# Performance work log

Measured on AMD Instinct MI355X. Metric: run time of the kernel, lower is better.

## Reference

```python
import jax, jax.numpy as jnp
from jax import lax

D_MODEL = 1024
BATCH = 2
SEQ = 8192
DEPTH = 2

CTX_LEN = 256
GRID_W = 64
ROPE_THETA = 10000.0
NORM_EPS = 1e-6

RET_HEADS = 4
RET_DK = 32
RET_DV = 64
RET_CHUNK = 128
RET_WIDTH = RET_HEADS * RET_DV
MLA_HEADS = 8
MLA_Q_RANK = 384
MLA_KV_RANK = 256
MLA_NOPE = 64
MLA_ROPE = 32
MLA_DV = 64
MLA_SCALE = (MLA_NOPE + MLA_ROPE) ** -0.5
ATTN_BLOCK = 128
MLA_WIDTH = MLA_HEADS * MLA_DV
POOL_WINDOWS = (2, 4, 8, 16)
POOL_GROUP = 64
POOL_WIDTH = 4 * POOL_GROUP

MIX_WIDTH = RET_WIDTH + MLA_WIDTH + POOL_WIDTH
IN_SECTIONS = (RET_HEADS * RET_DK, RET_HEADS * RET_DK, RET_WIDTH, RET_WIDTH,
               MLA_Q_RANK, MLA_KV_RANK, MLA_ROPE, POOL_WIDTH)
IN_WIDTH = 2 * RET_HEADS * RET_DK + 2 * RET_WIDTH + MLA_Q_RANK + MLA_KV_RANK + MLA_ROPE + POOL_WIDTH

D_FF = 2816
CONV_WIDTH = 3


def rms_norm(x, g):
    xf = x.astype(jnp.float32)
    y = xf * lax.rsqrt(jnp.mean(xf * xf, axis=-1, keepdims=True) + NORM_EPS)
    return (y * g.astype(jnp.float32)).astype(x.dtype)


def modulate(h, shift, scale):
    return h * (1.0 + scale) + shift


def split_in_proj(p):
    offs = []
    acc = 0
    for s in IN_SECTIONS[:-1]:
        acc += s
        offs.append(acc)
    return jnp.split(p, offs, axis=-1)


def split_heads(t, n_heads):
    B, T, _ = t.shape
    return t.reshape(B, T, n_heads, -1).transpose(0, 2, 1, 3)


def merge_heads(t):
    B, H, T, d = t.shape
    return t.transpose(0, 2, 1, 3).reshape(B, T, H * d)


def axial_rope_tables(rows, rot_dim):
    row = jnp.repeat(jnp.arange(rows, dtype=jnp.float32), GRID_W)
    col = jnp.tile(jnp.arange(GRID_W, dtype=jnp.float32), rows)
    n_freq = rot_dim // 4
    inv = ROPE_THETA ** (-jnp.arange(n_freq, dtype=jnp.float32) / n_freq)
    ang = jnp.concatenate([row[:, None] * inv, col[:, None] * inv], axis=-1)
    return jnp.cos(ang), jnp.sin(ang)


def apply_rope(x, cos, sin):
    xf = x.astype(jnp.float32)
    h = xf.shape[-1] // 2
    x1, x2 = xf[..., :h], xf[..., h:]
    return jnp.concatenate([x1 * cos - x2 * sin, x2 * cos + x1 * sin], axis=-1).astype(x.dtype)


def retention_chunkwise(q, k, v, log_g, s0, include_diag):
    B, H, T, _ = q.shape
    dv = v.shape[-1]
    n = T // RET_CHUNK
    idx = jnp.arange(RET_CHUNK, dtype=jnp.float32)
    diff = idx[:, None] - idx[None, :]
    mask = diff >= (0.0 if include_diag else 1.0)
    dmat = jnp.where(mask, jnp.exp(log_g[:, None, None] * jnp.maximum(diff, 0.0)), 0.0)
    q_dec = jnp.exp(log_g[:, None] * (idx + 1.0))[:, :, None]
    k_dec = jnp.exp(log_g[:, None] * (RET_CHUNK - 1.0 - idx))[:, :, None]
    c_dec = jnp.exp(log_g * RET_CHUNK)[:, None, None]

    def chunks(t):
        return jnp.moveaxis(t.reshape(B, H, n, RET_CHUNK, t.shape[-1]), 2, 0)

    def step(s, inp):
        qi, ki, vi = inp
        a = jnp.einsum('bhqd,bhkd->bhqk', qi, ki) * dmat
        o = jnp.einsum('bhqk,bhkv->bhqv', a, vi) + jnp.einsum('bhqd,bhdv->bhqv', qi * q_dec, s)
        s = s * c_dec + jnp.einsum('bhkd,bhkv->bhdv', ki * k_dec, vi)
        return s, o

    _, o = lax.scan(step, s0, (chunks(q), chunks(k), chunks(v)))
    return jnp.moveaxis(o, 0, 2).reshape(B, H, T, dv)


def retention_mixer(lat, ctx, decay_f, decay_b, cos, sin, with_ctx_out):
    log_gf = jax.nn.log_sigmoid(decay_f.astype(jnp.float32))
    log_gb = jax.nn.log_sigmoid(decay_b.astype(jnp.float32))

    def ret_q(q, rotate):
        q = split_heads(q, RET_HEADS).astype(jnp.float32)
        return apply_rope(q, cos, sin) if rotate else q

    def ret_kv(k, v, rotate):
        k = split_heads(k, RET_HEADS).astype(jnp.float32) * (RET_DK ** -0.5)
        if rotate:
            k = apply_rope(k, cos, sin)
        return k, split_heads(v, RET_HEADS).astype(jnp.float32)

    def bidir(q, k, v, s_f, s_b):
        fwd = retention_chunkwise(q, k, v, log_gf, s_f, True)
        bwd = retention_chunkwise(jnp.flip(q, 2), jnp.flip(k, 2), jnp.flip(v, 2), log_gb, s_b, False)
        return fwd + jnp.flip(bwd, 2)

    def finish(o, g):
        o = o * lax.rsqrt(jnp.mean(o * o, axis=-1, keepdims=True) + NORM_EPS)
        return (merge_heads(o) * jax.nn.silu(g.astype(jnp.float32))).astype(g.dtype)

    kc, vc = ret_kv(ctx[1], ctx[2], False)
    tc = kc.shape[2]
    m = jnp.arange(tc, dtype=jnp.float32)
    s_f = jnp.einsum('bhmd,bhme->bhde', kc * jnp.exp(log_gf[:, None] * (tc - 1.0 - m))[:, :, None], vc)
    s_b = jnp.einsum('bhmd,bhme->bhde', kc * jnp.exp(log_gb[:, None] * m)[:, :, None], vc)

    ql = ret_q(lat[0], True)
    kl, vl = ret_kv(lat[1], lat[2], True)
    y_lat = finish(bidir(ql, kl, vl, s_f, s_b), lat[3])
    y_ctx = None
    if with_ctx_out:
        z = jnp.zeros_like(s_f)
        y_ctx = finish(bidir(ret_q(ctx[0], False), kc, vc, z, z), ctx[3])
    return y_lat, y_ctx


def mla_attend(qn, qr, kn, kr, v):
    s = jnp.einsum('bhqd,bhkd->bhqk', qn, kn) + jnp.einsum('bhqr,bkr->bhqk', qr, kr)
    p = jax.nn.softmax(s.astype(jnp.float32) * MLA_SCALE, axis=-1)
    return jnp.einsum('bhqk,bhkd->bhqd', p.astype(v.dtype), v)


def mla_mixer(lat, ctx, q_norm_g, w_uq, kv_norm_g, w_ukv, cos, sin, with_ctx_out):

    def queries(cq, rotate):
        B, T, _ = cq.shape
        q = (rms_norm(cq, q_norm_g) @ w_uq).reshape(B, T, MLA_HEADS, MLA_NOPE + MLA_ROPE).transpose(0, 2, 1, 3)
        qn, qr = q[..., :MLA_NOPE], q[..., MLA_NOPE:]
        return qn, (apply_rope(qr, cos, sin) if rotate else qr)

    def keys_values(ckv, kr, rotate):
        B, T, _ = ckv.shape
        kv = (rms_norm(ckv, kv_norm_g) @ w_ukv).reshape(B, T, MLA_HEADS, MLA_NOPE + MLA_DV).transpose(0, 2, 1, 3)
        kr = apply_rope(kr, cos, sin) if rotate else kr
        return kv[..., :MLA_NOPE], kr, kv[..., MLA_NOPE:]

    kn_c, kr_c, v_c = keys_values(ctx[1], ctx[2], False)
    kn_l, kr_l, v_l = keys_values(lat[1], lat[2], True)
    kn = jnp.concatenate([kn_c, kn_l], axis=2)
    kr = jnp.concatenate([kr_c, kr_l], axis=1)
    v = jnp.concatenate([v_c, v_l], axis=2)

    qn, qr = queries(lat[0], True)
    B, H, T, _ = qn.shape
    nb = T // ATTN_BLOCK

    def blocks(t):
        return jnp.moveaxis(t.reshape(B, H, nb, ATTN_BLOCK, t.shape[-1]), 2, 0)

    o = lax.map(lambda qb: mla_attend(qb[0], qb[1], kn, kr, v), (blocks(qn), blocks(qr)))
    y_lat = merge_heads(jnp.moveaxis(o, 0, 2).reshape(B, H, T, MLA_DV))
    y_ctx = None
    if with_ctx_out:
        qn_c, qr_c = queries(ctx[0], False)
        y_ctx = merge_heads(mla_attend(qn_c, qr_c, kn_c, kr_c, v_c))
    return y_lat, y_ctx


def pool_mixer(x, pool_w, pool_scale):
    B, T, _ = x.shape
    xf = x.astype(jnp.float32)
    cs = jnp.pad(jnp.cumsum(xf, axis=1), ((0, 0), (1, 0), (0, 0)))
    t = jnp.arange(T)
    parts = []
    for gi, w in enumerate(POOL_WINDOWS):
        sl = slice(gi * POOL_GROUP, (gi + 1) * POOL_GROUP)
        lo = jnp.clip(t - w // 2, 0, T)
        hi = jnp.clip(t + w - w // 2, 0, T)
        csg = cs[:, :, sl]
        mean = (csg[:, hi] - csg[:, lo]) / (hi - lo).astype(jnp.float32)[None, :, None]
        parts.append(mean - xf[:, :, sl])
    d = jnp.stack(parts, axis=2)
    y = jnp.einsum('btgc,gcd->btgd', d, pool_w.astype(jnp.float32)).reshape(B, T, POOL_WIDTH)
    return (y * pool_scale.astype(jnp.float32)).astype(x.dtype)


def conv_ffn(h, w_up, conv_w, conv_b, w_down):
    u = h @ w_up
    up = jnp.pad(u, ((0, 0), (1, 1), (0, 0)))
    u = up[:, :-2] * conv_w[0] + up[:, 1:-1] * conv_w[1] + up[:, 2:] * conv_w[2] + conv_b
    a, b = jnp.split(u, 2, axis=-1)
    return (jax.nn.silu(a) * b) @ w_down


def trunk_layer(x, xc, mod, mod_c, norm1_g, w_in, ret_decay_f, ret_decay_b, mla_q_norm_g, w_uq,
                mla_kv_norm_g, w_ukv, pool_w, pool_scale, w_out, norm2_g, w_up, conv_w, conv_b, w_down,
                cos_r, sin_r, cos_m, sin_m, with_ctx_out):
    sh1, sc1, g1, sh2, sc2, g2 = jnp.split(mod, 6, axis=-1)
    sh1c, sc1c, g1c, sh2c, sc2c, g2c = jnp.split(mod_c, 6, axis=-1)
    p = split_in_proj(modulate(rms_norm(x, norm1_g), sh1, sc1) @ w_in)
    pc = split_in_proj(modulate(rms_norm(xc, norm1_g), sh1c, sc1c) @ w_in)

    y_ret, y_ret_c = retention_mixer((p[0], p[1], p[2], p[3]), (pc[0], pc[1], pc[2], pc[3]),
                                     ret_decay_f, ret_decay_b, cos_r, sin_r, with_ctx_out)
    y_mla, y_mla_c = mla_mixer((p[4], p[5], p[6]), (pc[4], pc[5], pc[6]), mla_q_norm_g, w_uq,
                               mla_kv_norm_g, w_ukv, cos_m, sin_m, with_ctx_out)
    y_pool = pool_mixer(p[7], pool_w, pool_scale)

    x = x + g1 * (jnp.concatenate([y_ret, y_mla, y_pool], axis=-1) @ w_out)
    x = x + g2 * conv_ffn(modulate(rms_norm(x, norm2_g), sh2, sc2), w_up, conv_w, conv_b, w_down)
    if with_ctx_out:
        y_pool_c = pool_mixer(pc[7], pool_w, pool_scale)
        xc = xc + g1c * (jnp.concatenate([y_ret_c, y_mla_c, y_pool_c], axis=-1) @ w_out)
        xc = xc + g2c * conv_ffn(modulate(rms_norm(xc, norm2_g), sh2c, sc2c), w_up, conv_w, conv_b, w_down)
    return x, xc


def setup_inputs(seed: int = 0) -> dict:
    key = jax.random.key(seed)
    ks = jax.random.split(key, 24)
    f32 = jnp.float32
    L = DEPTH

    def nrm(k, shape, scale):
        return jax.random.normal(k, shape, f32) * scale

    def gain(k, shape):
        return 1.0 + 0.02 * jax.random.normal(k, shape, f32)

    heads = jnp.arange(RET_HEADS, dtype=f32)
    decay_logit = jnp.log(jnp.exp2(5.0 + heads) - 1.0)
    return {
        'x': nrm(ks[0], (BATCH, SEQ, D_MODEL), 1.0),
        'c': nrm(ks[1], (BATCH, D_MODEL), 1.0),
        'ctx': nrm(ks[2], (BATCH, CTX_LEN, D_MODEL), 1.0),
        'c_ctx': nrm(ks[3], (D_MODEL,), 1.0),
        'w_mod': nrm(ks[4], (L, D_MODEL, 6 * D_MODEL), 0.5 * D_MODEL ** -0.5),
        'b_mod': nrm(ks[5], (L, 6 * D_MODEL), 0.01),
        'norm1_g': gain(ks[6], (L, D_MODEL)),
        'w_in': nrm(ks[7], (L, D_MODEL, IN_WIDTH), D_MODEL ** -0.5),
        'ret_decay_f': decay_logit + nrm(ks[8], (L, RET_HEADS), 0.1),
        'ret_decay_b': decay_logit + nrm(ks[9], (L, RET_HEADS), 0.1),
        'mla_q_norm_g': gain(ks[10], (L, MLA_Q_RANK)),
        'w_uq': nrm(ks[11], (L, MLA_Q_RANK, MLA_HEADS * (MLA_NOPE + MLA_ROPE)), MLA_Q_RANK ** -0.5),
        'mla_kv_norm_g': gain(ks[12], (L, MLA_KV_RANK)),
# ... rest of the reference not shown
```

## Files before the change

kernel.hip:

```cpp
#include <hip/hip_runtime.h>
#include <hip/hip_cooperative_groups.h>
#include <cstdio>
#include <cstdint>
namespace cg = cooperative_groups;

#ifndef MK_MULTI
#define MK_MULTI 0
#endif

namespace pg8 {
#define PG8_LAS __attribute__((address_space(3)))
typedef unsigned short bf16_t;
typedef short bf16x8 __attribute__((ext_vector_type(8)));
typedef float f32x4 __attribute__((ext_vector_type(4)));
typedef unsigned u32x4 __attribute__((ext_vector_type(4)));
constexpr int BM = 256, BK = 64, HALF = 128, HTB = HALF * BK * 2  , STAGE_BYTES = 8 * HTB, NXCD = 8, WGM = 8;

__host__ __device__ __forceinline__ int lds_byte(int r, int c) { const int st = (r >> 4) * 2 + (c >> 5), rr = r & 15, cc = c & 31, ob = rr * 64 + cc * 2; return st * 1024 + (ob ^ (((ob >> 9) & 1) << 5)); }
__host__ __device__ __forceinline__ void stage_rc(int b, int& R, int& C) { const int st = b / 1024, sb = b % 1024, swz = sb ^ (((sb >> 9) & 1) << 5); R = (st >> 1) * 16 + swz / 64; C = (st & 1) * 32 + (swz % 64) / 2; }
__host__ __device__ __forceinline__ int perm32(int rho) { const int n = rho >> 4, i = rho & 15; return 8 * (i >> 2) + 4 * n + (i & 3); }

struct Unit { int pm, pn; };
struct Gemm { const bf16_t* A; const bf16_t* Bt; int M, N, K, lda, ldb; };

// ... 92 lines not shown
            f32x4 wa[3], wb[3];
#pragma unroll
            for (int k = 0; k < 3; ++k) { wa[k] = *(const f32x4*)(cw + k * 5632 + ch0); wb[k] = *(const f32x4*)(cw + k * 5632 + 2816 + ch0); }
            const f32x4 ba = *(const f32x4*)(cb + ch0), bb = *(const f32x4*)(cb + 2816 + ch0);
#pragma unroll
            for (int ai = 0; ai < 2; ++ai) { const int g = 2 * ai + wr;
                f32x4 bu[2], bd[2];
#pragma unroll
                for (int bj = 0; bj < 2; ++bj) { const int col = bj * HALF + cb0 + n * 16; const f32x4 zz = {0.f, 0.f, 0.f, 0.f};
                    bu[bj] = g > 0 ? *(const PG8_LAS f32x4*)(LAST + (g - 1) * 256 + col) : zz; bd[bj] = g < 3 ? *(const PG8_LAS f32x4*)(FIRST + (g + 1) * 256 + col) : zz; }
#pragma unroll
                for (int m = 0; m < 4; ++m) { float o[4];
#pragma unroll
                    for (int e = 0; e < 4; ++e) { float up[2], dn[2];
#pragma unroll
                        for (int bj = 0; bj < 2; ++bj) { const float cur = acc[ai][bj][m][n][e];
                            float x = dpp0<0x111>(cur);
                            if (m > 0) x += dpp0<0x10F>(acc[ai][bj][m - 1][n][e]); else x += (fr == 0 ? bu[bj][e] : 0.f);
                            float y = dpp0<0x101>(cur);
                            if (m < 3) y += dpp0<0x11F>(acc[ai][bj][m + 1][n][e]); else y += (fr == 15 ? bd[bj][e] : 0.f);
                            up[bj] = x; dn[bj] = y; }
                        const float ua = wa[0][e] * up[0] + wa[1][e] * acc[ai][0][m][n][e] + wa[2][e] * dn[0] + ba[e];
                        const float ub = wb[0][e] * up[1] + wb[1][e] * acc[ai][1][m][n][e] + wb[2][e] * dn[1] + bb[e];
                        o[e] = ua / (1.0f + __expf(-ua)) * ub; }
                    typedef unsigned u32x2 __attribute__((ext_vector_type(2))); u32x2 w; w.x = cvt_pk_bf16(o[0], o[1]); w.y = cvt_pk_bf16(o[2], o[3]);
                    *(u32x2*)(ACT + (size_t)(u.pm * BM + ai * HALF + wr * 64 + m * 16 + fr) * 2816 + ch0) = w; } } }
    }
};

template <class Epi, class Sched, bool ALIGN_EPI = false, bool SP2 = false>
__device__ __forceinline__ void gemm_phase(PG8_LAS unsigned char* lds, const Gemm g, const Sched& S, const Epi& E) {
    int tid = threadIdx.x; asm volatile("" : "+v"(tid));
    const int wid = __builtin_amdgcn_readfirstlane(tid >> 6), lane = tid & 63, wr = wid >> 2, wc = wid & 3, fr = lane & 15, fq = lane >> 4;
    int K = g.K; asm volatile("" : "+s"(K));
    const int nt = K / BK;
    unsigned voffA[2], voffB[2];
#pragma unroll
    for (int i = 0; i < 2; ++i) { int R, C; stage_rc(tid * 16 + i * 8192, R, C); const int Rb = Epi::PERM ? ((R & ~31) + perm32(R & 31)) : R;
        voffA[i] = (unsigned)(R * g.lda + C) * 2u; voffB[i] = (unsigned)(Rb * g.ldb + C) * 2u; }
    const size_t kstep = (size_t)(BK * 2);
    const size_t hstepA = (size_t)HALF * g.lda * 2, hstepB = (size_t)HALF * g.ldb * 2;
    const size_t tstepA = 2 * hstepA, tstepB = 2 * hstepB;
    const unsigned ldsw = (unsigned)wid * 1024u;
    const int aoff = lds_byte(wr * 64 + fr, fq * 8), boff = lds_byte(wc * 32 + fr, fq * 8);
#define PG8_SA(b, h) (((b) * 2 + (h)) * HTB)
#define PG8_SB(b, h) ((4 + (b) * 2 + (h)) * HTB)
#define PG8_STAGE(bufoff, gbase, voff) do { _Pragma("unroll") for (int _i = 0; _i < 2; ++_i) \
// ... 117 lines not shown
constexpr int LDS_BYTES = 147456;
constexpr size_t OFF_X = 0, OFF_HN = 69206016, OFF_W = 103809024, OFF_MOD = 152174592, OFF_ROPE = 152436736, OFF_OV = 153485312;
constexpr size_t OV_Q = 0, OV_KN = 25952256, OV_VT = 43253760, OV_SLOC = 60555264, OV_SIN = 69206016, OV_U = 0;
constexpr size_t OFF_PART = 250100224;
constexpr size_t OFF_EDGE = 258488832;
constexpr size_t WS_NEED = OFF_EDGE + 5947392;
constexpr size_t W_IN = 0, W_UQ = 1835008, W_KN = 2129920, W_V = 2260992, W_OUT = 2392064, W_UP = 3440640, W_DN = 9207808, W_LAYER = 12091392;

struct Params {
    const float *x, *c, *ctx, *c_ctx, *w_mod, *b_mod, *norm1_g, *w_in, *ret_decay_f, *ret_decay_b, *mla_q_norm_g, *w_uq, *mla_kv_norm_g, *w_ukv,
        *pool_w, *pool_scale, *w_out, *norm2_g, *w_up, *conv_w, *conv_b, *w_down, *final_norm_g;
    float* out; unsigned char* ws; int ph_lo, ph_hi;
};

DEV int otid() { int t = threadIdx.x; asm volatile("" : "+v"(t)); return t; }
DEV float bf2f(unsigned short x) { return __uint_as_float((unsigned)x << 16); }
DEV unsigned f2bf(float f) { unsigned u = __float_as_uint(f); return (u + 0x7fffu + ((u >> 16) & 1u)) >> 16; }
DEV unsigned pk2(float lo, float hi) { return f2bf(lo) | (f2bf(hi) << 16); }
DEV float wave_sum(float v) {
#pragma unroll
    for (int o = 1; o < 64; o <<= 1) v += __shfl_xor(v, o);
    return v;
}
DEV float siluf(float x) { return x / (1.0f + __expf(-x)); }
DEV int crow(int r, int hi) { return (r & 3) + 8 * (r >> 2) + 4 * hi; }
DEV bf16x8 pack8(float a0, float a1, float a2, float a3, float a4, float a5, float a6, float a7) {
    u32x4 w; w.x = pg8::cvt_pk_bf16(a0, a1); w.y = pg8::cvt_pk_bf16(a2, a3); w.z = pg8::cvt_pk_bf16(a4, a5); w.w = pg8::cvt_pk_bf16(a6, a7);
    return __builtin_bit_cast(bf16x8, w);
}
DEV int row_mi(int r) { const int b = r / RB; const int s = r - b * RB; return s < NCTX ? 2 : b; }

DEV void transpose_item(const float* W, int K, int Nsrc, bf16_t* WT, int n0, int cs, int k0, float* scr, int lane) {
#pragma unroll
    for (int i = 0; i < 32; ++i) { const int kk = 2 * i + (lane >> 5); scr[kk * 33 + (lane & 31)] = cs >= 0 ? W[(size_t)(k0 + kk) * Nsrc + cs + (lane & 31)] : 0.f; }
    asm volatile("s_waitcnt lgkmcnt(0)" ::: "memory");
    const int c = lane & 7;
#pragma unroll
    for (int j = 0; j < 4; ++j) { const int n = (lane >> 3) + 8 * j; const float* s = scr + (8 * c) * 33 + n;
        u32x4 o; o.x = pk2(s[0 * 33], s[1 * 33]); o.y = pk2(s[2 * 33], s[3 * 33]); o.z = pk2(s[4 * 33], s[5 * 33]); o.w = pk2(s[6 * 33], s[7 * 33]);
        *(u32x4*)(WT + (size_t)(n0 + n) * K + k0 + 8 * c) = o; }
    asm volatile("s_waitcnt lgkmcnt(0)" ::: "memory");
}
DEV int map_in(int n0) { return n0 < 1440 ? n0 : (n0 < INW ? -2 : -1); }
DEV int map_kn(int n0) { return (n0 >> 6) * 128 + (n0 & 63); }
DEV int map_v(int n0) { return (n0 >> 6) * 128 + 64 + (n0 & 63); }
DEV int map_up(int n0) { const int pn = n0 >> 8, w = n0 & 255; return w < 128 ? 128 * pn + w : DFF + 128 * pn + (w - 128); }

// ... 112 lines not shown

DEV void phase_pool(const Params& p) {
    const int tid = otid(); const bf16_t* P = (const bf16_t*)p.out; bf16_t* MIX = (bf16_t*)(p.ws + OFF_HN);
    for (int idx = blockIdx.x * NWG_T + tid; idx < R * 32; idx += gridDim.x * NWG_T) { const int r = idx >> 5, cg = idx & 31; const int half = 1 << (cg >> 3);
        const int b = r / RB, s = r - b * RB; const int seq0 = s < NCTX ? b * RB : b * RB + NCTX; const int T = s < NCTX ? NCTX : TL; const int t = r - seq0;
        const int lo = max(t - half, 0), hi = min(t + half, T); float sum[8];
#pragma unroll
        for (int j = 0; j < 8; ++j) sum[j] = 0.f;
        const bf16_t* base = P + (size_t)seq0 * INW + 1440 + cg * 8;
        { bf16x8 wv[16]; const bf16x8 zz = {0, 0, 0, 0, 0, 0, 0, 0};
#pragma unroll
          for (int k = 0; k < 16; ++k) { const int tt = t - 8 + k; wv[k] = (tt >= lo && tt < hi) ? *(const bf16x8*)(base + (size_t)tt * INW) : zz; }
#pragma unroll
          for (int k = 0; k < 16; ++k)
#pragma unroll
              for (int j = 0; j < 8; ++j) sum[j] += bf2f((unsigned short)wv[k][j]); }
        const bf16x8 me = *(const bf16x8*)(base + (size_t)t * INW); const float ic = 1.0f / (float)(hi - lo); float o[8];
#pragma unroll
        for (int j = 0; j < 8; ++j) o[j] = sum[j] * ic - bf2f((unsigned short)me[j]);
        *(bf16x8*)(MIX + (size_t)r * 1024 + 768 + cg * 8) = pack8(o[0], o[1], o[2], o[3], o[4], o[5], o[6], o[7]); }
}

DEV float log2_sigmoid(float d) { return -log1pf(__expf(-d)) * 1.4426950408889634f; }
DEV void states_item(const Params& p, int l, unsigned char* lds, int it) {
    const int tid = otid(); const bf16_t* P = (const bf16_t*)p.out; const f32x2* rope = (const f32x2*)(p.ws + OFF_ROPE);
    float* SLOC = (float*)(p.ws + OFF_OV + OV_SLOC);
    const int gc = it >> 2, h = it & 3;
    bf16_t* kk = (bf16_t*)lds;
    bf16_t* vv = kk + 128 * 32;
    float* dec = (float*)(vv + 128 * 64);
    const int cb = gc % 66; const bool lat = cb >= 2; const int t0 = (cb - 2) * 128; const int r0 = gc * 128;
    if (tid < 256) { const int dir = tid >> 7, idx = tid & 127;
        const float lg = log2_sigmoid((dir == 0 ? p.ret_decay_f : p.ret_decay_b)[l * 4 + h]); dec[tid] = exp2f(lg * (dir == 0 ? (float)(127 - idx) : (float)idx)); }
    else { const int task = tid - 256; const int tok = task >> 1, c = task & 1;
        const bf16_t* src = P + (size_t)(r0 + tok) * INW + 128 + h * 32 + 8 * c; const bf16x8 lo = *(const bf16x8*)src, hi = *(const bf16x8*)(src + 16);
        float o1[8], o2[8];
#pragma unroll
        for (int j = 0; j < 8; ++j) { float x1 = bf2f((unsigned short)lo[j]), x2 = bf2f((unsigned short)hi[j]);
            if (lat) { const f32x2 cs = rope[(t0 + tok) * 16 + 8 * c + j]; const float y1 = x1 * cs.x - x2 * cs.y, y2 = x2 * cs.x + x1 * cs.y; x1 = y1; x2 = y2; }
            o1[j] = x1 * 0.17677669529663687f; o2[j] = x2 * 0.17677669529663687f; }
        bf16_t* dst = kk + tok * 32 + 8 * c;
        *(bf16x8*)dst = pack8(o1[0], o1[1], o1[2], o1[3], o1[4], o1[5], o1[6], o1[7]); *(bf16x8*)(dst + 16) = pack8(o2[0], o2[1], o2[2], o2[3], o2[4], o2[5], o2[6], o2[7]); }
    for (int task = tid; task < 1024; task += NWG_T) { const int tok = task >> 3, ch = task & 7; *(u32x4*)(vv + tok * 64 + ch * 8) = *(const u32x4*)(P + (size_t)(r0 + tok) * INW + 256 + h * 64 + ch * 8); }
    __syncthreads();
    { const int d = tid >> 4, dvg = tid & 15; float af[4], ab[4];
#pragma unroll
      for (int j = 0; j < 4; ++j) { af[j] = 0.f; ab[j] = 0.f; }
#pragma unroll 4
      for (int i = 0; i < 128; ++i) { const float kv = bf2f(kk[i * 32 + d]); const float kf = kv * dec[i], kb = kv * dec[128 + i];
          const u32x2 v = *(const u32x2*)(vv + i * 64 + dvg * 4);
          const float v0 = bf2f(v.x & 0xffff), v1 = bf2f(v.x >> 16), v2 = bf2f(v.y & 0xffff), v3 = bf2f(v.y >> 16);
          af[0] += kf * v0; af[1] += kf * v1; af[2] += kf * v2; af[3] += kf * v3; ab[0] += kb * v0; ab[1] += kb * v1; ab[2] += kb * v2; ab[3] += kb * v3; }
      float* of = SLOC + ((size_t)(gc * 4 + h) * 2 + 0) * 2048 + d * 64 + dvg * 4;
      *(f32x4*)of = (f32x4){af[0], af[1], af[2], af[3]}; *(f32x4*)(of + 2048) = (f32x4){ab[0], ab[1], ab[2], ab[3]}; }
    __syncthreads();
}
DEV void scan_threads(const Params& p, int l, int gid) {
    if (gid >= 32768) return;
    const int e = gid & 2047, dir = (gid >> 11) & 1, h = (gid >> 12) & 3, b = gid >> 14;
    const float* SLOC = (const float*)(p.ws + OFF_OV + OV_SLOC); float* SIN = (float*)(p.ws + OFF_OV + OV_SIN);
    const float gC = exp2f(log2_sigmoid((dir == 0 ? p.ret_decay_f : p.ret_decay_b)[l * 4 + h]) * 128.f);
    float S = 0.f;
#pragma unroll 6
    for (int st = 0; st < 66; ++st) { const int cb = dir == 0 ? st : (st < 2 ? 1 - st : 67 - st); const size_t idx = ((size_t)((b * 66 + cb) * 4 + h) * 2 + dir) * 2048 + e;
        const float v = SLOC[idx]; SIN[idx] = S; S = S * gC + v; }
}

constexpr int AT_KP = 208, AT_VP = 136, AT_KB = 64 * AT_KP, AT_VBS = 64 * AT_VP, AT_V0 = 2 * AT_KB;
DEV float at_max32(const f32x16& s0, const f32x16& s1) {
    float m0 = __builtin_fmaxf(__builtin_fmaxf(s0[0], s0[1]), s0[2]), m1 = __builtin_fmaxf(__builtin_fmaxf(s1[0], s1[1]), s1[2]);
    m0 = __builtin_fmaxf(__builtin_fmaxf(m0, s0[3]), s0[4]); m1 = __builtin_fmaxf(__builtin_fmaxf(m1, s1[3]), s1[4]);
    m0 = __builtin_fmaxf(__builtin_fmaxf(m0, s0[5]), s0[6]); m1 = __builtin_fmaxf(__builtin_fmaxf(m1, s1[5]), s1[6]);
    m0 = __builtin_fmaxf(__builtin_fmaxf(m0, s0[7]), s0[8]); m1 = __builtin_fmaxf(__builtin_fmaxf(m1, s1[7]), s1[8]);
    m0 = __builtin_fmaxf(__builtin_fmaxf(m0, s0[9]), s0[10]); m1 = __builtin_fmaxf(__builtin_fmaxf(m1, s1[9]), s1[10]);
    m0 = __builtin_fmaxf(__builtin_fmaxf(m0, s0[11]), s0[12]); m1 = __builtin_fmaxf(__builtin_fmaxf(m1, s1[11]), s1[12]);
    m0 = __builtin_fmaxf(__builtin_fmaxf(m0, s0[13]), s0[14]); m1 = __builtin_fmaxf(__builtin_fmaxf(m1, s1[13]), s1[14]);
    return __builtin_fmaxf(__builtin_fmaxf(m0, s0[15]), __builtin_fmaxf(m1, s1[15]));
}
DEV void attn_unit(const Params& p, unsigned char* lds, int u) {
    const int tid = otid(), lane = tid & 63, wid = tid >> 6, l32 = lane & 31, hi = lane >> 5;
    const bf16_t* Q = (const bf16_t*)(p.ws + OFF_OV + OV_Q); const bf16_t* KN = (const bf16_t*)(p.ws + OFF_OV + OV_KN); const bf16_t* VT = (const bf16_t*)(p.ws + OFF_OV + OV_VT);
    const bf16_t* P = (const bf16_t*)p.out; bf16_t* MIX = (bf16_t*)(p.ws + OFF_HN); const f32x2* rope = (const f32x2*)(p.ws + OFF_ROPE);
    const bool isctx = u >= 512; int b, h, qrow0, NT;
    if (!isctx) { b = u >> 8; h = (u >> 5) & 7; qrow0 = b * RB + NCTX + (u & 31) * 256; NT = 132; } else { const int v = u - 512; b = v >> 3; h = v & 7; qrow0 = b * RB; NT = 4; }
    const int krow0 = b * RB; const int qrow = qrow0 + wid * 32 + l32;
    bf16x8 qf[6];
    { const bf16_t* qp = Q + (size_t)qrow * 768 + h * 96 + hi * 8;
#pragma unroll
      for (int d0 = 0; d0 < 6; ++d0) qf[d0] = *(const bf16x8*)(qp + d0 * 16);
      if (!isctx) { const f32x2* rp = rope + (size_t)(qrow - (b * RB + NCTX)) * 16 + hi * 8;
#pragma unroll
          for (int j = 0; j < 8; ++j) { const f32x2 cs = rp[j]; const float x1 = bf2f((unsigned short)qf[4][j]), x2 = bf2f((unsigned short)qf[5][j]);
              qf[4][j] = (short)f2bf(x1 * cs.x - x2 * cs.y); qf[5][j] = (short)f2bf(x2 * cs.x + x1 * cs.y); } } }
    const bf16_t* sp[3]; int sstep[3], lo[3];
#pragma unroll
    for (int k = 0; k < 2; ++k) { const int c = tid + k * 512; const int key = c / 12, part = c - key * 12; lo[k] = key * AT_KP + part * 16;
        if (part < 8) { sp[k] = KN + (size_t)(krow0 + key) * 512 + h * 64 + part * 8; sstep[k] = 64 * 512; } else { sp[k] = P + (size_t)(krow0 + key) * INW + 1408 + (part - 8) * 8; sstep[k] = 64 * INW; } }
    { const int dv = tid >> 3, kc = tid & 7; lo[2] = dv * AT_VP + kc * 16; sp[2] = VT + (size_t)(h * 64 + dv) * R + krow0 + kc * 8; sstep[2] = 64; }
    const bool hasK2 = tid < 256;
    u32x4 st[3];
#define AT_GLOADK() do { st[0] = *(const u32x4*)sp[0]; sp[0] += sstep[0]; if (hasK2) { st[1] = *(const u32x4*)sp[1]; sp[1] += sstep[1]; } } while (0)
#define AT_GLOADV() do { st[2] = *(const u32x4*)sp[2]; sp[2] += sstep[2]; } while (0)
#define AT_LSTOREK(buf) do { *(u32x4*)((buf) + lo[0]) = st[0]; if (hasK2) *(u32x4*)((buf) + lo[1]) = st[1]; } while (0)
#define AT_LSTOREV(buf) do { unsigned char* d_ = (buf) + lo[2]; *(u32x2*)d_ = (u32x2){st[2].x, st[2].y}; *(u32x2*)(d_ + 8) = (u32x2){st[2].z, st[2].w}; } while (0)
#define AT_SB() __builtin_amdgcn_sched_barrier(0)
    f32x16 o0, o1, sa0, sa1, sb0, sb1, negm;
#pragma unroll
    for (int r = 0; r < 16; ++r) { o0[r] = 0.f; o1[r] = 0.f; sa0[r] = 0.f; sa1[r] = 0.f; negm[r] = 0.f; }
    float mrun = 0.f, lsum = 0.f;
    __syncthreads();
    AT_GLOADK(); AT_GLOADV(); AT_LSTOREK(lds); AT_LSTOREV(lds + AT_V0);
    AT_GLOADK(); AT_LSTOREK(lds + AT_KB);
    __syncthreads();
    { const unsigned char* ka = lds + l32 * AT_KP + hi * 16;
#pragma unroll
      for (int d0 = 0; d0 < 6; ++d0) { const bf16x8 a0 = *(const bf16x8*)(ka + d0 * 32), a1 = *(const bf16x8*)(ka + 32 * AT_KP + d0 * 32);
          sa0 = __builtin_amdgcn_mfma_f32_32x32x16_bf16(a0, qf[d0], sa0, 0, 0, 0); sa1 = __builtin_amdgcn_mfma_f32_32x32x16_bf16(a1, qf[d0], sa1, 0, 0, 0); } }
#define AT_STEP(SA0, SA1, SB0, SB1, tt) do { \
        const int t_ = (tt); const bool nxt_ = t_ + 1 < NT; \
        const unsigned char* kb_ = lds + ((t_ + 1) & 1) * AT_KB; const unsigned char* vb_ = lds + AT_V0 + (t_ & 1) * AT_VBS; \
        if (t_ + 2 < NT) AT_GLOADK(); \
        if (nxt_) AT_GLOADV(); \
        bf16x8 kfr[12]; u32x2 vfr[16]; \
        { const unsigned char* ka = kb_ + l32 * AT_KP + hi * 16; \
          _Pragma("unroll") for (int d0 = 0; d0 < 6; ++d0) { kfr[2 * d0] = *(const bf16x8*)(ka + d0 * 32); kfr[2 * d0 + 1] = *(const bf16x8*)(ka + 32 * AT_KP + d0 * 32); } } \
        { const float mx = mxc; \
          if (t_ == 0 || __any(mx > 8.0f)) { \
              const float rm = fmaxf(mx, __shfl_xor(mx, 32)); const float delta = (t_ == 0) ? rm : fmaxf(rm, 0.f); const float alpha = (t_ == 0) ? 1.0f : __builtin_amdgcn_exp2f(-delta); \
              mrun += delta; \
              _Pragma("unroll") for (int r = 0; r < 16; ++r) { SA0[r] -= delta; SA1[r] -= delta; o0[r] *= alpha; o1[r] *= alpha; } \
              lsum *= alpha; { const float nm = -mrun; _Pragma("unroll") for (int r = 0; r < 16; ++r) negm[r] = nm; } } } \
        float ls0 = 0.f, ls1 = 0.f; \
        AT_SB(); \
        _Pragma("unroll") for (int i = 0; i < 8; ++i) { \
            if (i == 0) SB0 = __builtin_amdgcn_mfma_f32_32x32x16_bf16(kfr[0], qf[0], negm, 0, 0, 0); else if (i == 1) SB1 = __builtin_amdgcn_mfma_f32_32x32x16_bf16(kfr[1], qf[0], negm, 0, 0, 0); \
            else if (i & 1) SB1 = __builtin_amdgcn_mfma_f32_32x32x16_bf16(kfr[i], qf[i >> 1], SB1, 0, 0, 0); else SB0 = __builtin_amdgcn_mfma_f32_32x32x16_bf16(kfr[i], qf[i >> 1], SB0, 0, 0, 0); \
            SA0[2 * i] = __builtin_amdgcn_exp2f(SA0[2 * i]); SA0[2 * i + 1] = __builtin_amdgcn_exp2f(SA0[2 * i + 1]); SA1[2 * i] = __builtin_amdgcn_exp2f(SA1[2 * i]); SA1[2 * i + 1] = __builtin_amdgcn_exp2f(SA1[2 * i + 1]); \
            ls0 += SA0[2 * i] + SA0[2 * i + 1]; ls1 += SA1[2 * i] + SA1[2 * i + 1]; \
            AT_SB(); } \
        { const unsigned char* va = vb_ + l32 * AT_VP + hi * 8; \
          _Pragma("unroll") for (int kj = 0; kj < 4; ++kj) { const unsigned char* vp = va + kj * 32; \
              vfr[4 * kj + 0] = *(const u32x2*)vp; vfr[4 * kj + 1] = *(const u32x2*)(vp + 16); vfr[4 * kj + 2] = *(const u32x2*)(vp + 32 * AT_VP); vfr[4 * kj + 3] = *(const u32x2*)(vp + 32 * AT_VP + 16); } } \
        bf16x8 pb[4]; \
        _Pragma("unroll") for (int i = 8; i < 12; ++i) { const int kj = i - 8; const int jp = kj & 1; \
            if (i & 1) SB1 = __builtin_amdgcn_mfma_f32_32x32x16_bf16(kfr[i], qf[i >> 1], SB1, 0, 0, 0); else SB0 = __builtin_amdgcn_mfma_f32_32x32x16_bf16(kfr[i], qf[i >> 1], SB0, 0, 0, 0); \
            if (kj < 2) pb[kj] = pack8(SA0[8 * jp + 0], SA0[8 * jp + 1], SA0[8 * jp + 2], SA0[8 * jp + 3], SA0[8 * jp + 4], SA0[8 * jp + 5], SA0[8 * jp + 6], SA0[8 * jp + 7]); \
            else        pb[kj] = pack8(SA1[8 * jp + 0], SA1[8 * jp + 1], SA1[8 * jp + 2], SA1[8 * jp + 3], SA1[8 * jp + 4], SA1[8 * jp + 5], SA1[8 * jp + 6], SA1[8 * jp + 7]); \
            AT_SB(); } \
        lsum += ls0 + ls1; \
        float mq0 = SB0[0], mq1 = SB1[0]; \
        _Pragma("unroll") for (int kj = 0; kj < 4; ++kj) { \
            const bf16x8 A0 = __builtin_bit_cast(bf16x8, (u32x4){vfr[4 * kj].x, vfr[4 * kj].y, vfr[4 * kj + 1].x, vfr[4 * kj + 1].y}); \
            const bf16x8 A1 = __builtin_bit_cast(bf16x8, (u32x4){vfr[4 * kj + 2].x, vfr[4 * kj + 2].y, vfr[4 * kj + 3].x, vfr[4 * kj + 3].y}); \
            o0 = __builtin_amdgcn_mfma_f32_32x32x16_bf16(A0, pb[kj], o0, 0, 0, 0); o1 = __builtin_amdgcn_mfma_f32_32x32x16_bf16(A1, pb[kj], o1, 0, 0, 0); \
            mq0 = __builtin_fmaxf(__builtin_fmaxf(mq0, SB0[4 * kj]), SB0[4 * kj + 1]); mq1 = __builtin_fmaxf(__builtin_fmaxf(mq1, SB1[4 * kj]), SB1[4 * kj + 1]); \
            mq0 = __builtin_fmaxf(__builtin_fmaxf(mq0, SB0[4 * kj + 2]), SB0[4 * kj + 3]); mq1 = __builtin_fmaxf(__builtin_fmaxf(mq1, SB1[4 * kj + 2]), SB1[4 * kj + 3]); \
            AT_SB(); } \
        mxc = __builtin_fmaxf(mq0, mq1);            \
        if (t_ + 2 < NT) AT_LSTOREK(lds + (t_ & 1) * AT_KB); \
        if (nxt_) AT_LSTOREV(lds + AT_V0 + ((t_ + 1) & 1) * AT_VBS); \
        __syncthreads(); \
    } while (0)
    float mxc = at_max32(sa0, sa1);
    for (int t = 0; t < NT; t += 2) { AT_STEP(sa0, sa1, sb0, sb1, t); AT_STEP(sb0, sb1, sa0, sa1, t + 1); }
    lsum += __shfl_xor(lsum, 32);
    const float inv = 1.0f / lsum;
    bf16_t* op = MIX + (size_t)qrow * 1024 + 256 + h * 64 + 4 * hi;
#pragma unroll
    for (int g4 = 0; g4 < 4; ++g4) { u32x2 w0, w1; w0.x = pk2(o0[4 * g4] * inv, o0[4 * g4 + 1] * inv); w0.y = pk2(o0[4 * g4 + 2] * inv, o0[4 * g4 + 3] * inv);
        w1.x = pk2(o1[4 * g4] * inv, o1[4 * g4 + 1] * inv); w1.y = pk2(o1[4 * g4 + 2] * inv, o1[4 * g4 + 3] * inv);
        *(u32x2*)(op + 8 * g4) = w0; *(u32x2*)(op + 32 + 8 * g4) = w1; }
#undef AT_GLOADK
#undef AT_GLOADV
#undef AT_LSTOREK
#undef AT_LSTOREV
#undef AT_STEP
#undef AT_SB
}

constexpr int RT_VP = 264, RT_SP = 144, RT_VB = 2 * 64 * RT_VP;
DEV void retout_unit(const Params& p, int l, unsigned char* lds, int u) {
    const int tid = otid(), lane = tid & 63, wid = tid >> 6, l32 = lane & 31, hi = lane >> 5;
    const int gc = u >> 1, hp = u & 1; const int cb = gc % 66; const bool lat = cb >= 2; const int t0 = (cb - 2) * 128; const int r0 = gc * 128;
    const bf16_t* P = (const bf16_t*)p.out; bf16_t* MIX = (bf16_t*)(p.ws + OFF_HN); const f32x2* rope = (const f32x2*)(p.ws + OFF_ROPE);
    const float* SIN = (const float*)(p.ws + OFF_OV + OV_SIN);
    bf16_t* VTl = (bf16_t*)lds; bf16_t* STl = (bf16_t*)(lds + RT_VB);
    __syncthreads();
    for (int task = tid; task < 2048; task += NWG_T) { const int hh = task >> 10, key = (task >> 3) & 127, ch = task & 7;
        const bf16x8 v = *(const bf16x8*)(P + (size_t)(r0 + key) * INW + 256 + (2 * hp + hh) * 64 + ch * 8);
#pragma unroll
        for (int j = 0; j < 8; ++j) VTl[(hh * 64 + ch * 8 + j) * (RT_VP / 2) + key] = (bf16_t)v[j]; }
    for (int task = tid; task < 8192; task += NWG_T) { const int dv = task & 63, k = (task >> 6) & 31, dir = (task >> 11) & 1, hh = task >> 12;
        STl[(hh * 64 + dv) * (RT_SP / 2) + dir * 32 + k] = (bf16_t)f2bf(SIN[((size_t)(gc * 4 + 2 * hp + hh) * 2 + dir) * 2048 + k * 64 + dv]); }
    __syncthreads();
    const int hh = wid >> 2, h = 2 * hp + hh, qblk = wid & 3; const int n = 32 * qblk + l32; const int rq = r0 + n;
    const float lf = log2_sigmoid(p.ret_decay_f[l * 4 + h]), lb = log2_sigmoid(p.ret_decay_b[l * 4 + h]);
    float qv0[8], qv1[8]; bf16x8 qf0, qf1;
    { const bf16_t* qp = P + (size_t)rq * INW + h * 32 + 8 * hi; const bf16x8 a = *(const bf16x8*)qp, c2 = *(const bf16x8*)(qp + 16);
#pragma unroll
      for (int j = 0; j < 8; ++j) { float x1 = bf2f((unsigned short)a[j]), x2 = bf2f((unsigned short)c2[j]);
          if (lat) { const f32x2 cs = rope[(size_t)(t0 + n) * 16 + 8 * hi + j]; const float y1 = x1 * cs.x - x2 * cs.y, y2 = x2 * cs.x + x1 * cs.y; x1 = y1; x2 = y2; }
          qv0[j] = x1; qv1[j] = x2; }
      qf0 = pack8(qv0[0], qv0[1], qv0[2], qv0[3], qv0[4], qv0[5], qv0[6], qv0[7]); qf1 = pack8(qv1[0], qv1[1], qv1[2], qv1[3], qv1[4], qv1[5], qv1[6], qv1[7]); }
    f32x16 o0, o1;
#pragma unroll
    for (int r = 0; r < 16; ++r) { o0[r] = 0.f; o1[r] = 0.f; }
    const unsigned char* vbase = (const unsigned char*)VTl + (size_t)(hh * 64 + l32) * RT_VP + hi * 8;
#pragma unroll
    for (int kb = 0; kb < 4; ++kb) {
        bf16x8 kf0, kf1;
        { const int key = 32 * kb + l32; const bf16_t* kp = P + (size_t)(r0 + key) * INW + 128 + h * 32 + 8 * hi; const bf16x8 a = *(const bf16x8*)kp, c2 = *(const bf16x8*)(kp + 16);
          float y1[8], y2[8];
#pragma unroll
          for (int j = 0; j < 8; ++j) { float x1 = bf2f((unsigned short)a[j]), x2 = bf2f((unsigned short)c2[j]);
              if (lat) { const f32x2 cs = rope[(size_t)(t0 + key) * 16 + 8 * hi + j]; const float z1 = x1 * cs.x - x2 * cs.y, z2 = x2 * cs.x + x1 * cs.y; x1 = z1; x2 = z2; }
              y1[j] = x1 * 0.17677669529663687f; y2[j] = x2 * 0.17677669529663687f; }
          kf0 = pack8(y1[0], y1[1], y1[2], y1[3], y1[4], y1[5], y1[6], y1[7]); kf1 = pack8(y2[0], y2[1], y2[2], y2[3], y2[4], y2[5], y2[6], y2[7]); }
        f32x16 s;
#pragma unroll
        for (int r = 0; r < 16; ++r) s[r] = 0.f;
        s = __builtin_amdgcn_mfma_f32_32x32x16_bf16(kf0, qf0, s, 0, 0, 0); s = __builtin_amdgcn_mfma_f32_32x32x16_bf16(kf1, qf1, s, 0, 0, 0);
#pragma unroll
        for (int r = 0; r < 16; ++r) { const int m = 32 * kb + crow(r, hi); const int dl = n - m; const float e = dl >= 0 ? lf * (float)dl : lb * (float)(-dl); s[r] *= __builtin_amdgcn_exp2f(e); }
#pragma unroll
        for (int jp = 0; jp < 2; ++jp) { const bf16x8 pb = pack8(s[8 * jp + 0], s[8 * jp + 1], s[8 * jp + 2], s[8 * jp + 3], s[8 * jp + 4], s[8 * jp + 5], s[8 * jp + 6], s[8 * jp + 7]);
            const unsigned char* vp = vbase + (32 * kb + 16 * jp) * 2;
            const u32x2 a00 = *(const u32x2*)vp, a01 = *(const u32x2*)(vp + 16), a10 = *(const u32x2*)(vp + 32 * RT_VP), a11 = *(const u32x2*)(vp + 32 * RT_VP + 16);
            const bf16x8 A0 = __builtin_bit_cast(bf16x8, (u32x4){a00.x, a00.y, a01.x, a01.y}), A1 = __builtin_bit_cast(bf16x8, (u32x4){a10.x, a10.y, a11.x, a11.y});
            o0 = __builtin_amdgcn_mfma_f32_32x32x16_bf16(A0, pb, o0, 0, 0, 0); o1 = __builtin_amdgcn_mfma_f32_32x32x16_bf16(A1, pb, o1, 0, 0, 0); }
    }
    { const float df = __builtin_amdgcn_exp2f(lf * (float)(n + 1)), db = __builtin_amdgcn_exp2f(lb * (float)(128 - n));
      const unsigned char* sbase = (const unsigned char*)STl + (size_t)(hh * 64 + l32) * RT_SP + hi * 16;
#pragma unroll
      for (int ks = 0; ks < 4; ++ks) { const float dd = ks < 2 ? df : db;
// ... 127 lines not shown
    LAS unsigned char* ldsl = (LAS unsigned char*)lds;
    const int ph_lo = p_arg.ph_lo, ph_hi = p_arg.ph_hi;
    volatile LAS unsigned* misc = (volatile LAS unsigned*)(ldsl + (LDS_BYTES - 64));
    { const int t0_ = otid(); if (t0_ < 16) misc[t0_] = 0u; }
    __syncthreads();
    if (ph_hi - ph_lo > 1) (void)xcd_barrier_post((unsigned*)(p_arg.ws + OFF_CTL), misc);
    for (int ph = ph_lo; ph < ph_hi; ++ph) {
        if (ph == 0) { KP(); phase_prep(p, lds); __syncthreads(); }
        else if (ph == N_PHASES - 1) { KP(); phase_final(p);
#if (DUPM >> 10) & 1
            for (int i = 0; i < 20; ++i) grid.sync();
#endif
        }
        else {
            const int l = (ph - 1) / PH_PER_LAYER, sp = (ph - 1) % PH_PER_LAYER;
            if (sp == 0) { KP(); if (l == 0) REP(9) { phase_prep_weights(p, lds); __syncthreads(); }
                phase_norm(p, l, 0, l == 0, l == 1 ? (const float*)(p.ws + OFF_MOD) + 2 * 6144 + 5120 : nullptr); }
            else if (sp == 1) { KP(); WL(); REP(1) { __syncthreads();
                pg8::Gemm g{HN, wl + W_IN, R, 1792, 1024, 1024, 1024}; pg8::StaticOrder S; S.init(R, 1792, G, bx);
                pg8::EpiStore E{P, INW, INW, 1.0f};
                pg8::gemm_phase<pg8::EpiStore, pg8::StaticOrder, true, true>(ldsl, g, S, E); } }
            else if (sp == 2) { KP(); phase_rowwise(p, l); __syncthreads();
                REP(2) phase_pool(p);
                REP(3) for (int it = bx; it < 528; it += G) states_item(p, l, lds, it); }
            else if (sp == 3) { KP(); WL(); REP(4) { __syncthreads();
                { pg8::Gemm g{P + 768, wl + W_UQ, R, 768, 384, INW, 384}; pg8::StaticOrder S; S.init(R, 768, G, bx);
                  pg8::EpiStore E{(bf16_t*)(p.ws + OFF_OV + OV_Q), 768, 768, 0.14724444f};
                  pg8::gemm_phase<pg8::EpiStore, pg8::StaticOrder, true, true>(ldsl, g, S, E); }
                __syncthreads();
                { pg8::Gemm g{P + 1152, wl + W_KN, R, 512, 256, INW, 256}; pg8::StaticOrder S; S.init(R, 512, G, (bx + 58) % G);
                  pg8::EpiStore E{(bf16_t*)(p.ws + OFF_OV + OV_KN), 512, 512, 1.0f};
                  pg8::gemm_phase<pg8::EpiStore, pg8::StaticOrder, true, true>(ldsl, g, S, E); }
                __syncthreads();
                { pg8::Gemm g{wl + W_V, P + 1152, 512, R, 256, 256, INW}; pg8::StaticOrder S; S.init(512, R, G, (bx + 182) % G);
                  pg8::EpiStore E{(bf16_t*)(p.ws + OFF_OV + OV_VT), R, R, 1.0f};
                  pg8::gemm_phase<pg8::EpiStore, pg8::StaticOrder, true, true>(ldsl, g, S, E); }
                if (bx >= G - 64) scan_threads(p, l, (bx - (G - 64)) * NWG_T + otid()); } }
            else if (sp == 4) { KP();
                REP(5) for (int u = vcu; u < (l == 0 ? 528 : 512); u += G) attn_unit(p, lds, u);
                REP(6) for (int u = G - 1 - bx; u < (l == 0 ? 264 : 256); u += G) retout_unit(p, l, lds, l == 0 ? u : u + 4 * (u >> 7) + 4); }
            else if (sp == 5) { KP(); WL(); __syncthreads();
                { pg8::Gemm g{HN, wl + W_OUT, R, 1024, 1024, 1024, 1024}; pg8::StaticOrder S; S.init(16384, 1024, G, bx, 1);
                  pg8::EpiResid E{X, modv + 2048, 0};
                  pg8::gemm_phase<pg8::EpiResid, pg8::StaticOrder, true, true>(ldsl, g, S, E); }
                if (l == 0 && bx < 32) { __syncthreads(); const int q = bx >> 3;
                  pg8::Gemm g{HN + q * 256, wl + W_OUT + q * 256, 512, 1024, 256, 1024, 1024}; pg8::StaticOrder S; S.init(512, 1024, G, bx & 7, 2);
                  pg8::EpiPart E{(float*)(p.ws + OFF_PART) + (size_t)q * 524288, 0};
// ... 52 lines not shown
```

Before: 2.337 ms.

## Use MFMA for retention chunk states, deepen attention K/V ring, cheaper SiLU

The per-chunk retention state computation moves from scalar FMA loops to 32x32x16 bf16 MFMAs. K and V are written transposed into LDS with the decay and scale folded into K, and each work item now covers two heads, with items assigned in reverse block order. The attention inner loop goes from a double-buffered to a four-deep K/V LDS ring and synchronises every other step. The retention output loop now issues all its global K loads up front, and SiLU uses exp2 with a hardware reciprocal instead of a division. The costs are more LDS use, slightly lower precision in SiLU and in the bf16-rounded decayed keys, and some risk in the relaxed barrier cadence.

```diff
diff --git a/kernel.hip b/kernel.hip
--- a/kernel.hip
+++ b/kernel.hip
@@ -138,7 +138,7 @@
                             up[bj] = x; dn[bj] = y; }
                         const float ua = wa[0][e] * up[0] + wa[1][e] * acc[ai][0][m][n][e] + wa[2][e] * dn[0] + ba[e];
                         const float ub = wb[0][e] * up[1] + wb[1][e] * acc[ai][1][m][n][e] + wb[2][e] * dn[1] + bb[e];
-                        o[e] = ua / (1.0f + __expf(-ua)) * ub; }
+                        o[e] = ua * __builtin_amdgcn_rcpf(1.0f + __builtin_amdgcn_exp2f(-1.4426950408889634f * ua)) * ub; }
                     typedef unsigned u32x2 __attribute__((ext_vector_type(2))); u32x2 w; w.x = cvt_pk_bf16(o[0], o[1]); w.y = cvt_pk_bf16(o[2], o[3]);
                     *(u32x2*)(ACT + (size_t)(u.pm * BM + ai * HALF + wr * 64 + m * 16 + fr) * 2816 + ch0) = w; } } }
     }
@@ -302,7 +302,7 @@
     for (int o = 1; o < 64; o <<= 1) v += __shfl_xor(v, o);
     return v;
 }
-DEV float siluf(float x) { return x / (1.0f + __expf(-x)); }
+DEV float siluf(float x) { return x * __builtin_amdgcn_rcpf(1.0f + __builtin_amdgcn_exp2f(-1.4426950408889634f * x)); }
 DEV int crow(int r, int hi) { return (r & 3) + 8 * (r >> 2) + 4 * hi; }
 DEV bf16x8 pack8(float a0, float a1, float a2, float a3, float a4, float a5, float a6, float a7) {
     u32x4 w; w.x = pg8::cvt_pk_bf16(a0, a1); w.y = pg8::cvt_pk_bf16(a2, a3); w.z = pg8::cvt_pk_bf16(a4, a5); w.w = pg8::cvt_pk_bf16(a6, a7);
@@ -461,38 +461,43 @@
 }
 
 DEV float log2_sigmoid(float d) { return -log1pf(__expf(-d)) * 1.4426950408889634f; }
+constexpr int ST_P = 272;
 DEV void states_item(const Params& p, int l, unsigned char* lds, int it) {
-    const int tid = otid(); const bf16_t* P = (const bf16_t*)p.out; const f32x2* rope = (const f32x2*)(p.ws + OFF_ROPE);
+    const int tid = otid(), lane = tid & 63, wid = tid >> 6, l32 = lane & 31, hi = lane >> 5;
+    const bf16_t* P = (const bf16_t*)p.out; const f32x2* rope = (const f32x2*)(p.ws + OFF_ROPE);
     float* SLOC = (float*)(p.ws + OFF_OV + OV_SLOC);
-    const int gc = it >> 2, h = it & 3;
-    bf16_t* kk = (bf16_t*)lds;
-    bf16_t* vv = kk + 128 * 32;
-    float* dec = (float*)(vv + 128 * 64);
+    const int gc = it >> 1, hp = it & 1;
+    unsigned char* VTl = lds;
+    unsigned char* KTl = lds + 2 * 64 * ST_P;
     const int cb = gc % 66; const bool lat = cb >= 2; const int t0 = (cb - 2) * 128; const int r0 = gc * 128;
-    if (tid < 256) { const int dir = tid >> 7, idx = tid & 127;
-        const float lg = log2_sigmoid((dir == 0 ? p.ret_decay_f : p.ret_decay_b)[l * 4 + h]); dec[tid] = exp2f(lg * (dir == 0 ? (float)(127 - idx) : (float)idx)); }
-    else { const int task = tid - 256; const int tok = task >> 1, c = task & 1;
-        const bf16_t* src = P + (size_t)(r0 + tok) * INW + 128 + h * 32 + 8 * c; const bf16x8 lo = *(const bf16x8*)src, hi = *(const bf16x8*)(src + 16);
-        float o1[8], o2[8];
-#pragma unroll
-        for (int j = 0; j < 8; ++j) { float x1 = bf2f((unsigned short)lo[j]), x2 = bf2f((unsigned short)hi[j]);
-            if (lat) { const f32x2 cs = rope[(t0 + tok) * 16 + 8 * c + j]; const float y1 = x1 * cs.x - x2 * cs.y, y2 = x2 * cs.x + x1 * cs.y; x1 = y1; x2 = y2; }
-            o1[j] = x1 * 0.17677669529663687f; o2[j] = x2 * 0.17677669529663687f; }
-        bf16_t* dst = kk + tok * 32 + 8 * c;
-        *(bf16x8*)dst = pack8(o1[0], o1[1], o1[2], o1[3], o1[4], o1[5], o1[6], o1[7]); *(bf16x8*)(dst + 16) = pack8(o2[0], o2[1], o2[2], o2[3], o2[4], o2[5], o2[6], o2[7]); }
-    for (int task = tid; task < 1024; task += NWG_T) { const int tok = task >> 3, ch = task & 7; *(u32x4*)(vv + tok * 64 + ch * 8) = *(const u32x4*)(P + (size_t)(r0 + tok) * INW + 256 + h * 64 + ch * 8); }
     __syncthreads();
-    { const int d = tid >> 4, dvg = tid & 15; float af[4], ab[4];
-#pragma unroll
-      for (int j = 0; j < 4; ++j) { af[j] = 0.f; ab[j] = 0.f; }
-#pragma unroll 4
-      for (int i = 0; i < 128; ++i) { const float kv = bf2f(kk[i * 32 + d]); const float kf = kv * dec[i], kb = kv * dec[128 + i];
-          const u32x2 v = *(const u32x2*)(vv + i * 64 + dvg * 4);
-          const float v0 = bf2f(v.x & 0xffff), v1 = bf2f(v.x >> 16), v2 = bf2f(v.y & 0xffff), v3 = bf2f(v.y >> 16);
-          af[0] += kf * v0; af[1] += kf * v1; af[2] += kf * v2; af[3] += kf * v3; ab[0] += kb * v0; ab[1] += kb * v1; ab[2] += kb * v2; ab[3] += kb * v3; }
-      float* of = SLOC + ((size_t)(gc * 4 + h) * 2 + 0) * 2048 + d * 64 + dvg * 4;
-      *(f32x4*)of = (f32x4){af[0], af[1], af[2], af[3]}; *(f32x4*)(of + 2048) = (f32x4){ab[0], ab[1], ab[2], ab[3]}; }
+    { const int tok = tid >> 2, hh = (tid >> 1) & 1, c = tid & 1; const int h = 2 * hp + hh;
+      const bf16_t* src = P + (size_t)(r0 + tok) * INW + 128 + h * 32 + 8 * c; const bf16x8 lo = *(const bf16x8*)src, hi8 = *(const bf16x8*)(src + 16);
+      const float df = exp2f(log2_sigmoid(p.ret_decay_f[l * 4 + h]) * (float)(127 - tok)) * 0.17677669529663687f, db = exp2f(log2_sigmoid(p.ret_decay_b[l * 4 + h]) * (float)tok) * 0.17677669529663687f;
+#pragma unroll
+      for (int j = 0; j < 8; ++j) { float x1 = bf2f((unsigned short)lo[j]), x2 = bf2f((unsigned short)hi8[j]);
+          if (lat) { const f32x2 cs = rope[(t0 + tok) * 16 + 8 * c + j]; const float y1 = x1 * cs.x - x2 * cs.y, y2 = x2 * cs.x + x1 * cs.y; x1 = y1; x2 = y2; }
+          bf16_t* kf = (bf16_t*)(KTl + ((hh * 2 + 0) * 32 + 8 * c + j) * ST_P) + tok; bf16_t* kb = (bf16_t*)(KTl + ((hh * 2 + 1) * 32 + 8 * c + j) * ST_P) + tok;
+          kf[0] = (bf16_t)f2bf(x1 * df); kb[0] = (bf16_t)f2bf(x1 * db);
+          *(bf16_t*)((unsigned char*)kf + 16 * ST_P) = (bf16_t)f2bf(x2 * df); *(bf16_t*)((unsigned char*)kb + 16 * ST_P) = (bf16_t)f2bf(x2 * db); } }
+    for (int task = tid; task < 2048; task += NWG_T) { const int hh = task >> 10, tok = (task >> 3) & 127, ch = task & 7;
+        const bf16x8 v = *(const bf16x8*)(P + (size_t)(r0 + tok) * INW + 256 + (2 * hp + hh) * 64 + ch * 8);
+#pragma unroll
+        for (int j = 0; j < 8; ++j) *((bf16_t*)(VTl + (hh * 64 + ch * 8 + j) * ST_P) + tok) = (bf16_t)v[j]; }
     __syncthreads();
+    { const int hh = wid >> 2, dir = (wid >> 1) & 1, dvb = wid & 1; const int h = 2 * hp + hh;
+      const unsigned char* ap = VTl + (hh * 64 + 32 * dvb + l32) * ST_P + hi * 16; const unsigned char* bp = KTl + ((hh * 2 + dir) * 32 + l32) * ST_P + hi * 16;
+      bf16x8 af[8], bfr[8];
+#pragma unroll
+      for (int ks = 0; ks < 8; ++ks) { af[ks] = *(const bf16x8*)(ap + ks * 32); bfr[ks] = *(const bf16x8*)(bp + ks * 32); }
+      f32x16 acc;
+#pragma unroll
+      for (int r = 0; r < 16; ++r) acc[r] = 0.f;
+#pragma unroll
+      for (int ks = 0; ks < 8; ++ks) acc = __builtin_amdgcn_mfma_f32_32x32x16_bf16(af[ks], bfr[ks], acc, 0, 0, 0);
+      float* o = SLOC + ((size_t)(gc * 4 + h) * 2 + dir) * 2048 + l32 * 64 + 32 * dvb + 4 * hi;
+#pragma unroll
+      for (int g4 = 0; g4 < 4; ++g4) *(f32x4*)(o + 8 * g4) = (f32x4){acc[4 * g4], acc[4 * g4 + 1], acc[4 * g4 + 2], acc[4 * g4 + 3]}; }
 }
 DEV void scan_threads(const Params& p, int l, int gid) {
     if (gid >= 32768) return;
@@ -505,7 +510,7 @@
         const float v = SLOC[idx]; SIN[idx] = S; S = S * gC + v; }
 }
 
-constexpr int AT_KP = 208, AT_VP = 136, AT_KB = 64 * AT_KP, AT_VBS = 64 * AT_VP, AT_V0 = 2 * AT_KB;
+constexpr int AT_KP = 208, AT_VP = 136, AT_KB = 64 * AT_KP, AT_VBS = 64 * AT_VP, AT_V0 = 4 * AT_KB;
 DEV float at_max32(const f32x16& s0, const f32x16& s1) {
     float m0 = __builtin_fmaxf(__builtin_fmaxf(s0[0], s0[1]), s0[2]), m1 = __builtin_fmaxf(__builtin_fmaxf(s1[0], s1[1]), s1[2]);
     m0 = __builtin_fmaxf(__builtin_fmaxf(m0, s0[3]), s0[4]); m1 = __builtin_fmaxf(__builtin_fmaxf(m1, s1[3]), s1[4]);
@@ -549,7 +554,8 @@
     float mrun = 0.f, lsum = 0.f;
     __syncthreads();
     AT_GLOADK(); AT_GLOADV(); AT_LSTOREK(lds); AT_LSTOREV(lds + AT_V0);
-    AT_GLOADK(); AT_LSTOREK(lds + AT_KB);
+    AT_GLOADK(); AT_GLOADV(); AT_LSTOREK(lds + AT_KB); AT_LSTOREV(lds + AT_V0 + AT_VBS);
+    AT_GLOADK(); AT_LSTOREK(lds + 2 * AT_KB);
     __syncthreads();
     { const unsigned char* ka = lds + l32 * AT_KP + hi * 16;
 #pragma unroll
@@ -557,9 +563,9 @@
           sa0 = __builtin_amdgcn_mfma_f32_32x32x16_bf16(a0, qf[d0], sa0, 0, 0, 0); sa1 = __builtin_amdgcn_mfma_f32_32x32x16_bf16(a1, qf[d0], sa1, 0, 0, 0); } }
 #define AT_STEP(SA0, SA1, SB0, SB1, tt) do { \
         const int t_ = (tt); const bool nxt_ = t_ + 1 < NT; \
-        const unsigned char* kb_ = lds + ((t_ + 1) & 1) * AT_KB; const unsigned char* vb_ = lds + AT_V0 + (t_ & 1) * AT_VBS; \
-        if (t_ + 2 < NT) AT_GLOADK(); \
-        if (nxt_) AT_GLOADV(); \
+        const unsigned char* kb_ = lds + ((t_ + 1) & 3) * AT_KB; const unsigned char* vb_ = lds + AT_V0 + (t_ & 3) * AT_VBS; \
+        if (t_ + 3 < NT) AT_GLOADK(); \
+        if (t_ + 2 < NT) AT_GLOADV(); \
         bf16x8 kfr[12]; u32x2 vfr[16]; \
         { const unsigned char* ka = kb_ + l32 * AT_KP + hi * 16; \
           _Pragma("unroll") for (int d0 = 0; d0 < 6; ++d0) { kfr[2 * d0] = *(const bf16x8*)(ka + d0 * 32); kfr[2 * d0 + 1] = *(const bf16x8*)(ka + 32 * AT_KP + d0 * 32); } } \
@@ -596,9 +602,9 @@
             mq0 = __builtin_fmaxf(__builtin_fmaxf(mq0, SB0[4 * kj + 2]), SB0[4 * kj + 3]); mq1 = __builtin_fmaxf(__builtin_fmaxf(mq1, SB1[4 * kj + 2]), SB1[4 * kj + 3]); \
             AT_SB(); } \
         mxc = __builtin_fmaxf(mq0, mq1);            \
-        if (t_ + 2 < NT) AT_LSTOREK(lds + (t_ & 1) * AT_KB); \
-        if (nxt_) AT_LSTOREV(lds + AT_V0 + ((t_ + 1) & 1) * AT_VBS); \
-        __syncthreads(); \
+        if (t_ + 3 < NT) AT_LSTOREK(lds + ((t_ + 3) & 3) * AT_KB); \
+        if (t_ + 2 < NT) AT_LSTOREV(lds + AT_V0 + ((t_ + 2) & 3) * AT_VBS); \
+        if (t_ & 1) __syncthreads(); \
     } while (0)
     float mxc = at_max32(sa0, sa1);
     for (int t = 0; t < NT; t += 2) { AT_STEP(sa0, sa1, sb0, sb1, t); AT_STEP(sb0, sb1, sa0, sa1, t + 1); }
@@ -645,10 +651,14 @@
 #pragma unroll
     for (int r = 0; r < 16; ++r) { o0[r] = 0.f; o1[r] = 0.f; }
     const unsigned char* vbase = (const unsigned char*)VTl + (size_t)(hh * 64 + l32) * RT_VP + hi * 8;
+    bf16x8 kga[4], kgc[4];
+#pragma unroll
+    for (int kb = 0; kb < 4; ++kb) { const bf16_t* kp = P + (size_t)(r0 + 32 * kb + l32) * INW + 128 + h * 32 + 8 * hi; kga[kb] = *(const bf16x8*)kp; kgc[kb] = *(const bf16x8*)(kp + 16); }
+    __builtin_amdgcn_sched_barrier(0);
 #pragma unroll
     for (int kb = 0; kb < 4; ++kb) {
         bf16x8 kf0, kf1;
-        { const int key = 32 * kb + l32; const bf16_t* kp = P + (size_t)(r0 + key) * INW + 128 + h * 32 + 8 * hi; const bf16x8 a = *(const bf16x8*)kp, c2 = *(const bf16x8*)(kp + 16);
+        { const int key = 32 * kb + l32; const bf16x8 a = kga[kb], c2 = kgc[kb];
           float y1[8], y2[8];
 #pragma unroll
           for (int j = 0; j < 8; ++j) { float x1 = bf2f((unsigned short)a[j]), x2 = bf2f((unsigned short)c2[j]);
@@ -822,7 +832,7 @@
                 pg8::gemm_phase<pg8::EpiStore, pg8::StaticOrder, true, true>(ldsl, g, S, E); } }
             else if (sp == 2) { KP(); phase_rowwise(p, l); __syncthreads();
                 REP(2) phase_pool(p);
-                REP(3) for (int it = bx; it < 528; it += G) states_item(p, l, lds, it); }
+                REP(3) for (int it = G - 1 - bx; it < 264; it += G) states_item(p, l, lds, it); __syncthreads(); }
             else if (sp == 3) { KP(); WL(); REP(4) { __syncthreads();
                 { pg8::Gemm g{P + 768, wl + W_UQ, R, 768, 384, INW, 384}; pg8::StaticOrder S; S.init(R, 768, G, bx);
                   pg8::EpiStore E{(bf16_t*)(p.ws + OFF_OV + OV_Q), 768, 768, 0.14724444f};
```

Measured after the change: 2.194 ms. -6.1%, faster.
